# Performance work log

Hardware: AMD Instinct MI355X
Metric: run time of the kernel (lower is better)

The kernel has to match this reference:

```python
"""Hybrid decoder trunk: DEPTH layers, each = sandwich-normed parallel-head-group token mixer
(GLA | HGRN2 | MLA head groups sharing one combined input projection and one output projection)
followed by a sandwich-normed dense SwiGLU FFN.

Inputs:  x (BATCH, SEQ, D_MODEL) float32, positions (BATCH, SEQ) int32, per-layer weights stacked on axis 0.
Output:  (BATCH, SEQ, D_MODEL) residual stream after DEPTH layers.
"""
import numpy as np
import jax, jax.numpy as jnp
from jax import lax

D_MODEL = 2048
BATCH = 2
SEQ = 4096
DEPTH = 4

D_MIX = D_MODEL
GLA_HEADS = 4
GLA_DK = 64
GLA_DV = 128
GLA_GATE_RANK = 16
GLA_GATE_NORMALIZER = 16.0
HGRN_HEADS = 4
HGRN_DK = 128
HGRN_DV = 128
MLA_HEADS = 8
MLA_Q_RANK = 512
MLA_KV_RANK = 512
MLA_NOPE = 128
MLA_ROPE = 64
MLA_DV = 128
ROPE_THETA = 10000.0
D_FF = -(-8 * D_MODEL // (3 * 256)) * 256
CHUNK = 64
Q_BLOCK = 128
EPS = 1e-6

IN_SIZES = (
    GLA_HEADS * GLA_DK,
    GLA_HEADS * GLA_DK,
    GLA_HEADS * GLA_DV,
    GLA_GATE_RANK,
    GLA_HEADS * GLA_DV,
    HGRN_HEADS * HGRN_DK,
    HGRN_HEADS * HGRN_DK,
    HGRN_HEADS * HGRN_DV,
    HGRN_HEADS * HGRN_DV,
    MLA_Q_RANK,
    MLA_KV_RANK,
    MLA_ROPE,
)
D_IN = sum(IN_SIZES)


def rms_norm(x, gain):
    xf = x.astype(jnp.float32)
    y = xf * lax.rsqrt(jnp.mean(xf * xf, axis=-1, keepdims=True) + EPS)
    return (y * gain.astype(jnp.float32)).astype(x.dtype)


def gated_head_norm(o, gate, gain):
    B, S, H, dv = o.shape
    y = rms_norm(o, gain) * jax.nn.silu(gate.reshape(B, S, H, dv))
    return y.reshape(B, S, H * dv)


def heads(t, n):
    B, S, _ = t.shape
    return t.reshape(B, S, n, -1).transpose(0, 2, 1, 3)


def chunk_gated_linear_attention(q, k, v, log_g, scale):
    """Causal S_t = diag(g_t) S_{t-1} + k_t^T v_t, o_t = S_t^T (scale*q_t), chunkwise.
    q,k,log_g: (B,H,T,dk); v: (B,H,T,dv) -> (B,H,T,dv) float32."""
    B, H, T, dk = q.shape
    dv = v.shape[-1]
    n = T // CHUNK

    def to_chunks(t):
        return t.astype(jnp.float32).reshape(B, H, n, CHUNK, t.shape[-1]).transpose(2, 0, 1, 3, 4)

    qc, kc, vc, gc = to_chunks(q) * scale, to_chunks(k), to_chunks(v), to_chunks(log_g)
    causal = jnp.tril(jnp.ones((CHUNK, CHUNK), dtype=bool))

    def step(S, inp):
        qi, ki, vi, gi = inp
        b = jnp.cumsum(gi, axis=-2)
        diff = b[..., :, None, :] - b[..., None, :, :]
        decay = jnp.exp(jnp.where(causal[:, :, None], diff, -jnp.inf))
        A = jnp.einsum('bhid,bhijd,bhjd->bhij', qi, decay, ki)
        o = A @ vi + jnp.einsum('bhid,bhde->bhie', qi * jnp.exp(b), S)
        b_last = b[..., -1:, :]
        S = jnp.exp(b_last[..., 0, :])[..., None] * S + jnp.einsum(
            'bhjd,bhje->bhde', ki * jnp.exp(b_last - b), vi)
        return S, o

    S0 = jnp.zeros((B, H, dk, dv), jnp.float32)
    _, o = lax.scan(step, S0, (qc, kc, vc, gc))
    return o.transpose(1, 2, 0, 3, 4).reshape(B, H, T, dv)


def apply_rope(x, cos, sin):
    xf = x.astype(jnp.float32)
    x1, x2 = jnp.split(xf, 2, axis=-1)
    y = jnp.concatenate([x1 * cos - x2 * sin, x2 * cos + x1 * sin], axis=-1)
    return y.astype(x.dtype)


def causal_mla_attention(q_nope, q_pe, k_nope, k_pe, v):
    """q_nope,k_nope: (B,H,T,NOPE); q_pe: (B,H,T,ROPE); k_pe: (B,T,ROPE) shared; v: (B,H,T,DV).
    Sweeps 128-query blocks with a causal mask. Returns (B,T,H,DV)."""
    B, H, T, dn = q_nope.shape
    dv = v.shape[-1]
    nb = T // Q_BLOCK
    scale = (MLA_NOPE + MLA_ROPE) ** -0.5
    qn = q_nope.reshape(B, H, nb, Q_BLOCK, dn).transpose(2, 0, 1, 3, 4)
    qp = q_pe.reshape(B, H, nb, Q_BLOCK, MLA_ROPE).transpose(2, 0, 1, 3, 4)
    starts = jnp.arange(nb, dtype=jnp.int32) * Q_BLOCK
    key_idx = jnp.arange(T, dtype=jnp.int32)

    def block(args):
        qn_b, qp_b, start = args
        s = (jnp.einsum('bhqd,bhkd->bhqk', qn_b, k_nope)
             + jnp.einsum('bhqr,bkr->bhqk', qp_b, k_pe)).astype(jnp.float32) * scale
        q_idx = start + jnp.arange(Q_BLOCK, dtype=jnp.int32)
        s = jnp.where(key_idx[None, :] <= q_idx[:, None], s, -jnp.inf)
        p = jax.nn.softmax(s, axis=-1).astype(v.dtype)
        return jnp.einsum('bhqk,bhkd->bhqd', p, v)

    o = lax.map(block, (qn, qp, starts))
    return o.transpose(1, 0, 3, 2, 4).reshape(B, T, H, dv)


def hybrid_mixer(h, cos, sin, lb, w_in, gla_gate_w2, gla_gate_b, gla_out_norm, hgrn_out_norm,
                 mla_q_norm, mla_wq_b, mla_kv_norm, mla_wkv_b, mla_out_norm, w_out):
    B, S, _ = h.shape
    proj = h @ w_in
    split_at = [int(c) for c in np.cumsum(IN_SIZES)[:-1]]
    (gq, gk, gv, g_low, g_out, hq, hf, hi, h_out, qc, kvc, kpe) = jnp.split(proj, split_at, axis=-1)

    log_a = jax.nn.log_sigmoid((g_low @ gla_gate_w2 + gla_gate_b).astype(jnp.float32)) / GLA_GATE_NORMALIZER
    o_gla = chunk_gated_linear_attention(heads(gq, GLA_HEADS), heads(gk, GLA_HEADS), heads(gv, GLA_HEADS),
                                         heads(log_a, GLA_HEADS), GLA_DK ** -0.5)
    y_gla = gated_head_norm(o_gla.transpose(0, 2, 1, 3).astype(h.dtype), g_out, gla_out_norm)

    log_f = jnp.logaddexp(jnp.log(lb), jnp.log1p(-lb) + jax.nn.log_sigmoid(hf.astype(jnp.float32)))
    k_h = 1.0 - jnp.exp(log_f)
    o_hg = chunk_gated_linear_attention(heads(jax.nn.silu(hq), HGRN_HEADS), heads(k_h, HGRN_HEADS),
                                        heads(hi, HGRN_HEADS), heads(log_f, HGRN_HEADS), 1.0)
    y_hg = gated_head_norm(o_hg.transpose(0, 2, 1, 3).astype(h.dtype), h_out, hgrn_out_norm)

    q = (rms_norm(qc, mla_q_norm) @ mla_wq_b).reshape(B, S, MLA_HEADS, MLA_NOPE + MLA_ROPE)
    q_nope, q_pe = q[..., :MLA_NOPE], apply_rope(q[..., MLA_NOPE:], cos[:, :, None, :], sin[:, :, None, :])
    kv = (rms_norm(kvc, mla_kv_norm) @ mla_wkv_b).reshape(B, S, MLA_HEADS, MLA_NOPE + MLA_DV)
    k_nope, v = kv[..., :MLA_NOPE], kv[..., MLA_NOPE:]
    k_pe = apply_rope(kpe, cos, sin)
    o_mla = causal_mla_attention(q_nope.transpose(0, 2, 1, 3), q_pe.transpose(0, 2, 1, 3),
                                 k_nope.transpose(0, 2, 1, 3), k_pe, v.transpose(0, 2, 1, 3))
    y_mla = rms_norm(o_mla.reshape(B, S, MLA_HEADS * MLA_DV), mla_out_norm)

    return jnp.concatenate([y_gla, y_hg, y_mla], axis=-1) @ w_out


def setup_inputs(seed: int = 0) -> dict:
    key = jax.random.key(seed)
    ks = jax.random.split(key, 24)
    L = DEPTH

    def w(k, shape, fan_in):
        return jax.random.normal(k, shape, jnp.float32) * fan_in ** -0.5

    def gain(k, shape):
        return 1.0 + 0.02 * jax.random.normal(k, shape, jnp.float32)

    return {
        "x": jax.random.normal(ks[0], (BATCH, SEQ, D_MODEL), jnp.float32),
        "positions": jnp.broadcast_to(jnp.arange(SEQ, dtype=jnp.int32), (BATCH, SEQ)),
        "attn_pre_norm": gain(ks[1], (L, D_MODEL)),
        "w_in": w(ks[2], (L, D_MODEL, D_IN), D_MODEL),
        "gla_gate_w2": w(ks[3], (L, GLA_GATE_RANK, GLA_HEADS * GLA_DK), GLA_GATE_RANK),
        "gla_gate_b": 0.1 * jax.random.normal(ks[4], (L, GLA_HEADS * GLA_DK), jnp.float32),
        "gla_out_norm": gain(ks[5], (L, GLA_DV)),
        "hgrn_lb_logits": 0.5 * jax.random.normal(ks[6], (L, HGRN_HEADS * HGRN_DK), jnp.float32),
        "hgrn_out_norm": gain(ks[7], (L, HGRN_DV)),
        "mla_q_norm": gain(ks[8], (L, MLA_Q_RANK)),
        "mla_wq_b": w(ks[9], (L, MLA_Q_RANK, MLA_HEADS * (MLA_NOPE + MLA_ROPE)), MLA_Q_RANK),
        "mla_kv_norm": gain(ks[10], (L, MLA_KV_RANK)),
        "mla_wkv_b": w(ks[11], (L, MLA_KV_RANK, MLA_HEADS * (MLA_NOPE + MLA_DV)), MLA_KV_RANK),
        "mla_out_norm": gain(ks[12], (L, MLA_HEADS * MLA_DV)),
        "w_out": w(ks[13], (L, D_MIX, D_MODEL), D_MIX),
        "attn_post_norm": gain(ks[14], (L, D_MODEL)),
        "ffn_pre_norm": gain(ks[15], (L, D_MODEL)),
        "w_gate": w(ks[16], (L, D_MODEL, D_FF), D_MODEL),
        "w_up": w(ks[17], (L, D_MODEL, D_FF), D_MODEL),
        "w_down": w(ks[18], (L, D_FF, D_MODEL), D_FF),
        "ffn_post_norm": gain(ks[19], (L, D_MODEL)),
    }


def reference(x, positions, attn_pre_norm, w_in, gla_gate_w2, gla_gate_b, gla_out_norm,
              hgrn_lb_logits, hgrn_out_norm, mla_q_norm, mla_wq_b, mla_kv_norm, mla_wkv_b,
              mla_out_norm, w_out, attn_post_norm, ffn_pre_norm, w_gate, w_up, w_down, ffn_post_norm):
    inv_freq = ROPE_THETA ** (-jnp.arange(0, MLA_ROPE, 2, dtype=jnp.float32) / MLA_ROPE)
    ang = positions.astype(jnp.float32)[..., None] * inv_freq
    cos, sin = jnp.cos(ang), jnp.sin(ang)
    cs = jnp.cumsum(jax.nn.softmax(hgrn_lb_logits.astype(jnp.float32), axis=0), axis=0)
    lower_bounds = cs - cs[0]

    for l in range(DEPTH):
        h = rms_norm(x, attn_pre_norm[l])
        m = hybrid_mixer(h, cos, sin, lower_bounds[l], w_in[l], gla_gate_w2[l], gla_gate_b[l],
                         gla_out_norm[l], hgrn_out_norm[l], mla_q_norm[l], mla_wq_b[l],
                         mla_kv_norm[l], mla_wkv_b[l], mla_out_norm[l], w_out[l])
        x = x + rms_norm(m, attn_post_norm[l])
        u = rms_norm(x, ffn_pre_norm[l])
        f = (jax.nn.silu(u @ w_gate[l]) * (u @ w_up[l])) @ w_down[l]
        x = x + rms_norm(f, ffn_post_norm[l])
    return x
```

## Files before the change

kernel.hip:

```cpp
#include <hip/hip_runtime.h>
#include <hip/hip_cooperative_groups.h>
#include <cstdio>
#include <cstdint>
namespace cg = cooperative_groups;
#ifndef MK_PER_PHASE
#define MK_PER_PHASE 0
#endif
namespace pg8 {
#define PG8_LAS __attribute__((address_space(3)))
typedef unsigned short bf16_t;
typedef short bf16x8 __attribute__((ext_vector_type(8)));
typedef float f32x4 __attribute__((ext_vector_type(4)));
typedef unsigned u32x4 __attribute__((ext_vector_type(4)));
constexpr int BM = 256, BK = 64, HALF = 128, HTB = HALF * BK * 2  , STAGE_BYTES = 8 * HTB, NXCD = 8, WGM = 8;

__host__ __device__ __forceinline__ int lds_byte(int r, int c) { const int st = (r >> 4) * 2 + (c >> 5), rr = r & 15, cc = c & 31, ob = rr * 64 + cc * 2; return st * 1024 + (ob ^ (((ob >> 9) & 1) << 5)); }
__host__ __device__ __forceinline__ void stage_rc(int b, int& R, int& C) { const int st = b / 1024, sb = b % 1024, swz = sb ^ (((sb >> 9) & 1) << 5); R = (st >> 1) * 16 + swz / 64; C = (st & 1) * 32 + (swz % 64) / 2; }
__host__ __device__ __forceinline__ int perm32(int rho) { const int n = rho >> 4, i = rho & 15; return 8 * (i >> 2) + 4 * n + (i & 3); }

struct Unit { int pm, pn; };
struct Gemm { const bf16_t* A; const bf16_t* Bt; int M, N, K, lda, ldb; };

struct StaticOrder {
    int nM, nN, nwg, G, c;
// ... 418 lines not shown
            const float* lg4 = a.lb_logits + h * 128 + d; const float l0 = lg4[0], l1 = lg4[512], l2 = lg4[1024], l3 = lg4[1536];
            const float mx = fmaxf(fmaxf(l0, l1), fmaxf(l2, l3)); const float e0 = __expf(l0 - mx), e1 = __expf(l1 - mx), e2 = __expf(l2 - mx), e3 = __expf(l3 - mx); const float inv = 1.f / (e0 + e1 + e2 + e3);
            lbv = (layer >= 1 ? e1 : 0.f) + (layer >= 2 ? e2 : 0.f) + (layer >= 3 ? e3 : 0.f); lbv *= inv;
#pragma unroll
            for (int tt = 0; tt < RPT; ++tt) { const int t = tg * RPT + tt; const float hf = bf2f(rk[tt]);
                const float sg = 1.f / (1.f + __expf(-hf)); const float f = lbv + (1.f - lbv) * sg;
                run += __logf(f); bc[t * DK + d] = run; }
        }
    }
    __syncthreads();
    { float off = 0.f; for (int s = 0; s < tg; ++s) off += bc[(s * RPT + RPT - 1) * DK + d];
      __syncthreads();
      if (tg > 0) for (int tt = 0; tt < RPT; ++tt) bc[(tg * RPT + tt) * DK + d] += off; }
    __syncthreads();
    {
        const float bmid = bc[32 * DK + d], blast = bc[63 * DK + d]; const float scale = TYPE ? 1.f : 0.125f;
        bf16* qe = (bf16*)(a.ws + (TYPE ? WS_QE_H : WS_QE_G));
#pragma unroll
        for (int tt = 0; tt < RPT; ++tt) { const int t = tg * RPT + tt; const float bb = bc[t * DK + d]; float q = bf2f(rq[tt]), k = bf2f(rk[tt]);
            if (TYPE == 1) { const float hq = q, hf = k; q = hq / (1.f + __expf(-hq)); k = (1.f - lbv) / (1.f + __expf(hf)); }
            q *= scale;
            qh[t * QS + d] = (bf16)f2bf(q * __expf(bb - bmid)); kh[t * QS + d] = (bf16)f2bf(k * __expf(bmid - bb));
            ktT[d * TS + t] = (bf16)f2bf(k * __expf(blast - bb));
            qe[(size_t)(t0 + t) * (4 * DK) + h * DK + d] = (bf16)f2bf(q * __expf(bb)); }
        if (tg == 0) ((float*)(a.ws + (TYPE ? WS_DL_H : WS_DL_G)))[(bh * 64 + c) * DK + d] = __expf(blast);
        const int e = tid & 127, tq = tid >> 7;
#pragma unroll
        for (int i = 0; i < 16; ++i) vT[e * TS + tq * 16 + i] = rv[i];
    }
    __syncthreads();
    if (wave < 4) {
        const int jb = wave & 1, ib = wave >> 1; f32x16 acc = Z16;
        if (!(jb == 1 && ib == 0)) acc = mm32<DK>(kh + 32 * jb * QS, QS, qh + 32 * ib * QS, QS, ql, g, acc);
        const int i = 32 * ib + ql;
#pragma unroll
        for (int rg = 0; rg < 4; ++rg) { const int j0 = 32 * jb + 8 * rg + 4 * g; float v[4];
#pragma unroll
            for (int e = 0; e < 4; ++e) v[e] = (j0 + e <= i) ? acc[4 * rg + e] : 0.f;
            u32x2 o; o.x = pk2(v[0], v[1]); o.y = pk2(v[2], v[3]); *(LAS u32x2*)(Ab + i * TS + j0) = o; }
    }
    __syncthreads();
    {
        const int eb = wave & 3, ib = wave >> 2; f32x16 acc = mm32<64>(vT + 32 * eb * TS, TS, Ab + 32 * ib * TS, TS, ql, g, Z16);
        float* oi = (float*)(a.ws + WS_OI) + (size_t)TYPE * MT * 512 + (size_t)(t0 + 32 * ib + ql) * 512 + h * 128 + 32 * eb + 4 * g;
#pragma unroll
        for (int rg = 0; rg < 4; ++rg) { f32x4 o = {acc[4 * rg], acc[4 * rg + 1], acc[4 * rg + 2], acc[4 * rg + 3]}; *(f32x4*)(oi + 8 * rg) = o; }
    }
    {
        float* ut = (float*)(a.ws + (TYPE ? WS_UT_H : WS_UT_G)) + (size_t)(bh * 64 + c) * 128 * DK;
#pragma unroll
        for (int bi = 0; bi < DK / 64; ++bi) { const int blk = wave + 8 * bi, eb = blk & 3, db = blk >> 2;
            f32x16 acc = mm32<64>(ktT + 32 * db * TS, TS, vT + 32 * eb * TS, TS, ql, g, Z16);
            float* up = ut + (size_t)(32 * eb + ql) * DK + 32 * db + 4 * g;
#pragma unroll
            for (int rg = 0; rg < 4; ++rg) { f32x4 o = {acc[4 * rg], acc[4 * rg + 1], acc[4 * rg + 2], acc[4 * rg + 3]}; *(f32x4*)(up + 8 * rg) = o; } }
    }
    __syncthreads();
}
__device__ __forceinline__ void scan_item(const Args& a, int si) {
    int tid_o = threadIdx.x; asm volatile("" : "+v"(tid_o)); const int tid = tid_o; const bool hg = si >= 32; const int DK = hg ? 128 : 64; const int idx = (hg ? si - 32 : si) * NTHR + tid;
    const int per_bh = 128 * DK / 4; const int bh = idx / per_bh, rem = idx % per_bh, e = rem / (DK / 4), d = 4 * (rem % (DK / 4));
    const float* ut = (const float*)(a.ws + (hg ? WS_UT_H : WS_UT_G)) + (size_t)bh * 64 * 128 * DK + (size_t)e * DK + d;
    bf16* sp = (bf16*)(a.ws + (hg ? WS_SP_H : WS_SP_G)) + (size_t)bh * 64 * 128 * DK + (size_t)e * DK + d;
    const float* dl = (const float*)(a.ws + (hg ? WS_DL_H : WS_DL_G)) + (size_t)bh * 64 * DK + d;
    f32x4 S = {0.f, 0.f, 0.f, 0.f}; const size_t cs = (size_t)128 * DK;
    for (int cb = 0; cb < 64; cb += 16) {
        f32x4 u[16], dd[16];
#pragma unroll
        for (int i = 0; i < 16; ++i) { u[i] = __builtin_nontemporal_load((const f32x4*)(ut + (size_t)(cb + i) * cs)); dd[i] = *(const f32x4*)(dl + (cb + i) * DK); }
#pragma unroll
        for (int i = 0; i < 16; ++i) { u32x2 o; o.x = pk2(S[0], S[1]); o.y = pk2(S[2], S[3]); *(u32x2*)(sp + (size_t)(cb + i) * cs) = o; S = dd[i] * S + u[i]; }
    }
}
__device__ __forceinline__ void gla_final_item(const Args& a, int layer, int item) {
    const int type = item >> 7, bh = (item >> 4) & 7, cg4 = item & 15; const int DK = type ? 128 : 64;
    int tid_o = threadIdx.x; asm volatile("" : "+v"(tid_o)); const int tid = tid_o, lane = tid & 63, wave = tid >> 6, ql = lane & 31, g = lane >> 5;
    const int b = bh >> 2, h = bh & 3, c = cg4 * 4 + (wave >> 1), t = b * SEQ + c * 64 + (wave & 1) * 32 + ql;
    const float* oi = (const float*)(a.ws + WS_OI) + (size_t)type * MT * 512 + (size_t)t * 512 + h * 128 + 4 * g;
    f32x16 acc[4];
#pragma unroll
    for (int eb = 0; eb < 4; ++eb)
#pragma unroll
        for (int rg = 0; rg < 4; ++rg) { const f32x4 v = *(const f32x4*)(oi + 32 * eb + 8 * rg); acc[eb][4 * rg] = v[0]; acc[eb][4 * rg + 1] = v[1]; acc[eb][4 * rg + 2] = v[2]; acc[eb][4 * rg + 3] = v[3]; }
    const bf16* qe = (const bf16*)(a.ws + (type ? WS_QE_H : WS_QE_G)) + (size_t)t * (4 * DK) + h * DK + 8 * g;
    const bf16* sp = (const bf16*)(a.ws + (type ? WS_SP_H : WS_SP_G)) + ((size_t)(bh * 64 + c) * 128 + ql) * DK + 8 * g;
    for (int s = 0; s < DK / 16; ++s) { const bf16x8 bq = *(const bf16x8*)(qe + 16 * s);
#pragma unroll
        for (int eb = 0; eb < 4; ++eb) { const bf16x8 as = *(const bf16x8*)(sp + (size_t)32 * eb * DK + 16 * s); acc[eb] = mfma32(as, bq, acc[eb]); } }
    float ss = 0.f;
#pragma unroll
    for (int eb = 0; eb < 4; ++eb)
#pragma unroll
        for (int r = 0; r < 16; ++r) ss += acc[eb][r] * acc[eb][r];
    ss += __shfl_xor(ss, 32);
    const float rstd = 1.f / sqrtf(ss * (1.f / 128.f) + EPS);
    const float* gn = (type ? a.hgrn_norm : a.gla_norm) + layer * 128 + 4 * g;
    const bf16* gt = (const bf16*)(a.ws + WS_PROJ) + (size_t)t * NIN + (type ? C_HO : C_GO) + h * 128 + 4 * g;
    bf16* y = (bf16*)(a.ws + WS_Y) + (size_t)t * DM + type * 512 + h * 128 + 4 * g;
    u32x2 gbv[16]; f32x4 gvv[16];
#pragma unroll
    for (int i = 0; i < 16; ++i) { const int eo = 32 * (i >> 2) + 8 * (i & 3); gbv[i] = *(const u32x2*)(gt + eo); gvv[i] = *(const f32x4*)(gn + eo); }
#pragma unroll
    for (int eb = 0; eb < 4; ++eb)
#pragma unroll
        for (int rg = 0; rg < 4; ++rg) { const int eo = 32 * eb + 8 * rg; const f32x4 gv = gvv[4 * eb + rg]; const u32x2 gb = gbv[4 * eb + rg];
            const float g0 = __builtin_bit_cast(float, gb.x << 16), g1 = __builtin_bit_cast(float, gb.x & 0xffff0000u), g2 = __builtin_bit_cast(float, gb.y << 16), g3 = __builtin_bit_cast(float, gb.y & 0xffff0000u);
            const float o0 = acc[eb][4 * rg] * rstd * gv[0] * g0 / (1.f + __expf(-g0)), o1 = acc[eb][4 * rg + 1] * rstd * gv[1] * g1 / (1.f + __expf(-g1));
            const float o2 = acc[eb][4 * rg + 2] * rstd * gv[2] * g2 / (1.f + __expf(-g2)), o3 = acc[eb][4 * rg + 3] * rstd * gv[3] * g3 / (1.f + __expf(-g3));
            u32x2 o; o.x = pk2(o0, o1); o.y = pk2(o2, o3); *(u32x2*)(y + eo) = o; }
}
__device__ __forceinline__ void kpe_rope(const Args& a) {
    const bf16* proj = (const bf16*)(a.ws + WS_PROJ); bf16* kpe = (bf16*)(a.ws + WS_KPE); const float* ct = (const float*)(a.ws + WS_COS); const float* st = (const float*)(a.ws + WS_SIN);
    int tid_o = threadIdx.x; asm volatile("" : "+v"(tid_o));
    for (int i = blockIdx.x * NTHR + tid_o; i < MT * 32; i += gridDim.x * NTHR) { const int row = i >> 5, j = i & 31;
        const float x1 = bf2f(proj[(size_t)row * NIN + C_KPE + j]), x2 = bf2f(proj[(size_t)row * NIN + C_KPE + 32 + j]); const float c = ct[i], s = st[i];
        *(unsigned*)(kpe + (size_t)row * 64 + 2 * j) = pk2(x1 * c - x2 * s, x2 * c + x1 * s); }
}
__device__ __forceinline__ void mla_out_norm(const Args& a) {
    bf16* y = (bf16*)(a.ws + WS_Y); const float* ssq = (const float*)(a.ws + WS_PS_O);
    int tid_o = threadIdx.x; asm volatile("" : "+v"(tid_o));
    const int i0 = blockIdx.x * NTHR + tid_o, stride = gridDim.x * NTHR;
    for (int ib = i0; ib < MT * 128; ib += 8 * stride) {
        u32x4 v[8]; f32x4 s0[8], s1[8];
#pragma unroll
        for (int k = 0; k < 8; ++k) { const int i = ib + k * stride; if (i < MT * 128) { const int row = i >> 7, cc = i & 127; v[k] = *(const u32x4*)(y + (size_t)row * DM + 1024 + cc * 8); s0[k] = *(const f32x4*)(ssq + (size_t)row * 8); s1[k] = *(const f32x4*)(ssq + (size_t)row * 8 + 4); } }
#pragma unroll
        for (int k = 0; k < 8; ++k) { const int i = ib + k * stride; if (i < MT * 128) { const int row = i >> 7, cc = i & 127;
            const float r = 1.f / sqrtf((((s0[k][0] + s0[k][1]) + (s0[k][2] + s0[k][3])) + ((s1[k][0] + s1[k][1]) + (s1[k][2] + s1[k][3]))) * (1.f / 1024.f) + EPS); u32x4 w = v[k];
#pragma unroll
            for (int e = 0; e < 4; ++e) { const float lo = __builtin_bit_cast(float, w[e] << 16) * r, hi = __builtin_bit_cast(float, w[e] & 0xffff0000u) * r; w[e] = pk2(lo, hi); }
            *(u32x4*)(y + (size_t)row * DM + 1024 + cc * 8) = w; } }
    }
}
constexpr int KSTR = 400, VSTR = 136, KBYTES = 64 * KSTR, VBYTES = 128 * VSTR, OSTR = 272;
__device__ __forceinline__ void attn_item(const Args& a, LAS unsigned char* lds, int b, int h, int qb, int t0, int t1, int part) {
    int tid_o = threadIdx.x; asm volatile("" : "+v"(tid_o)); const int tid = tid_o, lane = tid & 63, wave = tid >> 6, ql = lane & 31, g = lane >> 5;
    const bf16* Q = (const bf16*)(a.ws + WS_Q); const bf16* KN = (const bf16*)(a.ws + WS_KN); const bf16* KP = (const bf16*)(a.ws + WS_KPE); const bf16* VT = (const bf16*)(a.ws + WS_VT);
    const int tq0 = b * SEQ + qb * 256 + wave * 32, qpos = qb * 256 + wave * 32 + ql;
    bf16x8 qf[12];
    { const bf16* qp = Q + (size_t)(tq0 + ql) * 1536 + h * 192 + 8 * g;
#pragma unroll
      for (int s = 0; s < 12; ++s) qf[s] = *(const bf16x8*)(qp + 16 * s); }
    f32x16 oacc[4] = {Z16, Z16, Z16, Z16}; float mrun = -1e30f, lrun = 0.f;
    const int nt = 4 * (qb + 1);
    int ksrc_off[3]; int kdst[3]; bool kpe_sel[3]; int vsrc_off[2]; int vdst[2];
#pragma unroll
    for (int i = 0; i < 3; ++i) { const int cid = tid + NTHR * i, key = cid / 24, cc = cid % 24; kpe_sel[i] = cc >= 16; kdst[i] = key * KSTR + cc * 16;
        ksrc_off[i] = kpe_sel[i] ? key * 64 + (cc - 16) * 8 : key * 1024 + h * 128 + cc * 8; }
#pragma unroll
    for (int i = 0; i < 2; ++i) { const int cid = tid + NTHR * i, row = cid >> 3, cc = cid & 7; vdst[i] = row * VSTR + cc * 16; vsrc_off[i] = (h * 128 + row) * MT + cc * 8; }
    u32x4 sk[3], sv[2];
#define ATT_GLOAD(t) do { const size_t tk = (size_t)(b * SEQ + (t) * 64); _Pragma("unroll") for (int i = 0; i < 3; ++i) sk[i] = kpe_sel[i] ? *(const u32x4*)(KP + tk * 64 + ksrc_off[i]) : *(const u32x4*)(KN + tk * 1024 + ksrc_off[i]); \
        _Pragma("unroll") for (int i = 0; i < 2; ++i) sv[i] = *(const u32x4*)(VT + (size_t)vsrc_off[i] + tk); } while (0)
#define ATT_LSTORE(buf) do { LAS unsigned char* kb_ = lds + (buf) * KBYTES; LAS unsigned char* vb_ = lds + 2 * KBYTES + (buf) * VBYTES; \
        _Pragma("unroll") for (int i = 0; i < 3; ++i) *(LAS u32x4*)(kb_ + kdst[i]) = sk[i]; _Pragma("unroll") for (int i = 0; i < 2; ++i) { *(LAS u32x2*)(vb_ + vdst[i]) = (u32x2){sv[i].x, sv[i].y}; *(LAS u32x2*)(vb_ + vdst[i] + 8) = (u32x2){sv[i].z, sv[i].w}; } } while (0)
    __syncthreads();
    ATT_GLOAD(t0); ATT_LSTORE(0);
    __syncthreads();
    for (int t = t0; t < t1; ++t) {
        if (t + 1 < t1) ATT_GLOAD(t + 1);
        const int bsel = (t - t0) & 1;
        const LAS unsigned char* kb_ = lds + bsel * KBYTES; const LAS unsigned char* vb_ = lds + 2 * KBYTES + bsel * VBYTES;
        f32x16 p0 = Z16, p1 = Z16;
        { const LAS unsigned char* kp = kb_ + ql * KSTR + 16 * g;
#pragma unroll
          for (int s = 0; s < 12; ++s) { const bf16x8 k0 = *(const LAS bf16x8*)(kp + 32 * s), k1 = *(const LAS bf16x8*)(kp + 32 * KSTR + 32 * s); p0 = mfma32(k0, qf[s], p0); p1 = mfma32(k1, qf[s], p1); } }
        if (t >= nt - 4) { const int kb0 = t * 64 + 4 * g; const float NEG = -__builtin_inff();
#pragma unroll
            for (int r = 0; r < 16; ++r) { const int kk = kb0 + (r & 3) + 8 * (r >> 2); if (kk > qpos) p0[r] = NEG; if (kk + 32 > qpos) p1[r] = NEG; } }
        float mx = p0[0];
#pragma unroll
        for (int r = 1; r < 16; ++r) mx = fmaxf(mx, p0[r]);
#pragma unroll
        for (int r = 0; r < 16; ++r) mx = fmaxf(mx, p1[r]);
        mx = fmaxf(mx, __shfl_xor(mx, 32));
        float mn = mrun;
        if (__builtin_amdgcn_ballot_w64(mx > mrun + 8.f) != 0ull) {
            mn = fmaxf(mrun, mx); const float alpha = __builtin_amdgcn_exp2f(mrun - mn); mrun = mn; lrun *= alpha;
#pragma unroll
            for (int db = 0; db < 4; ++db) oacc[db] = oacc[db] * alpha; }
        float rs = 0.f;
#pragma unroll
        for (int r = 0; r < 16; ++r) { p0[r] = __builtin_amdgcn_exp2f(p0[r] - mn); p1[r] = __builtin_amdgcn_exp2f(p1[r] - mn); rs += p0[r] + p1[r]; }
        lrun += rs;
        bf16x8 pf[4];
        { u32x4 w;
          w.x = pk2(p0[0], p0[1]); w.y = pk2(p0[2], p0[3]); w.z = pk2(p0[4], p0[5]); w.w = pk2(p0[6], p0[7]); pf[0] = __builtin_bit_cast(bf16x8, w);
          w.x = pk2(p0[8], p0[9]); w.y = pk2(p0[10], p0[11]); w.z = pk2(p0[12], p0[13]); w.w = pk2(p0[14], p0[15]); pf[1] = __builtin_bit_cast(bf16x8, w);
          w.x = pk2(p1[0], p1[1]); w.y = pk2(p1[2], p1[3]); w.z = pk2(p1[4], p1[5]); w.w = pk2(p1[6], p1[7]); pf[2] = __builtin_bit_cast(bf16x8, w);
          w.x = pk2(p1[8], p1[9]); w.y = pk2(p1[10], p1[11]); w.z = pk2(p1[12], p1[13]); w.w = pk2(p1[14], p1[15]); pf[3] = __builtin_bit_cast(bf16x8, w); }
#pragma unroll
        for (int db = 0; db < 4; ++db) { const LAS unsigned char* vp = vb_ + (32 * db + ql) * VSTR + 8 * g;
#pragma unroll
            for (int sl = 0; sl < 4; ++sl) { const u32x2 lo = *(const LAS u32x2*)(vp + 32 * sl), hi = *(const LAS u32x2*)(vp + 32 * sl + 16); const u32x4 w = {lo.x, lo.y, hi.x, hi.y};
                oacc[db] = mfma32(__builtin_bit_cast(bf16x8, w), pf[sl], oacc[db]); } }
        if (t + 1 < t1) ATT_LSTORE(bsel ^ 1);
        __syncthreads();
    }
#undef ATT_GLOAD
#undef ATT_LSTORE
    const float lt = lrun + __shfl_xor(lrun, 32), inv = 1.f / lt;
    LAS unsigned char* ob = lds + wave * (32 * OSTR);
#pragma unroll
    for (int db = 0; db < 4; ++db)
#pragma unroll
        for (int rg = 0; rg < 4; ++rg) { const float o0 = oacc[db][4 * rg] * inv, o1 = oacc[db][4 * rg + 1] * inv, o2 = oacc[db][4 * rg + 2] * inv, o3 = oacc[db][4 * rg + 3] * inv;
            u32x2 o; o.x = pk2(o0, o1); o.y = pk2(o2, o3); *(LAS u32x2*)(ob + ql * OSTR + (32 * db + 8 * rg + 4 * g) * 2) = o; }
    LDS_WAIT(); asm volatile("" ::: "memory");
    bf16* dst; int pitch;
    if (part < 0) { dst = (bf16*)(a.ws + WS_Y) + (size_t)tq0 * DM + 1024 + h * 128; pitch = DM; }
    else { const size_t rec = ((size_t)((part * 16 + b * 8 + h) * 8 + (qb - 8)) * 256 + wave * 32); dst = (bf16*)(a.ws + WS_MB) + rec * 128; pitch = 128;
        if (g == 0) { float* ml = (float*)(a.ws + WS_ML) + (rec + ql) * 2; ml[0] = mrun; ml[1] = lt; } }
#pragma unroll
    for (int i = 0; i < 8; ++i) { const int cid = lane + 64 * i, row = cid >> 4, cc = cid & 15; const u32x4 v = *(const LAS u32x4*)(ob + row * OSTR + cc * 16);
        *(u32x4*)(dst + (size_t)row * pitch + cc * 8) = v; }
}
__device__ __forceinline__ void attn_queue(const Args& a, LAS unsigned char* lds, unsigned* ctr) {
    int tid_o = threadIdx.x; asm volatile("" : "+v"(tid_o)); const int tid = tid_o; const int grp = blockIdx.x & 7;
    volatile LAS unsigned* slot = (volatile LAS unsigned*)(lds + 131072 + 160);
    for (;;) {
        if (tid == 0) *slot = __hip_atomic_fetch_add(ctr + grp, 1u, __ATOMIC_RELAXED, __HIP_MEMORY_SCOPE_AGENT);
        __syncthreads();
        const int idx = (int)*slot;
        if (idx >= 48) break;
        const int bh = 2 * grp + (idx & 1), k = idx >> 1; int qb, part;
        if (k < 20) { const int j = k / 5, r = k % 5; if (r == 0) { qb = 7 - j; part = -1; } else if (r < 3) { qb = 15 - 2 * j; part = r - 1; } else { qb = 14 - 2 * j; part = r - 3; } }
        else { qb = 23 - k; part = -1; }
        const int nt = 4 * (qb + 1);
        attn_item(a, lds, bh >> 3, bh & 7, qb, part == 1 ? nt / 2 : 0, part == 0 ? nt / 2 : nt, part);
    }
}
__device__ __forceinline__ void mla_finish(const Args& a) {
    int tid_o = threadIdx.x; asm volatile("" : "+v"(tid_o)); const int tid = tid_o, lane = tid & 63, wave = tid >> 6; const int gw = blockIdx.x * NWAVES + wave, NGW = gridDim.x * NWAVES;
    bf16* y = (bf16*)(a.ws + WS_Y); const bf16* po = (const bf16*)(a.ws + WS_MB); const float* ml = (const float*)(a.ws + WS_ML);
    for (int row = gw; row < MT; row += NGW) { const int b = row >> 12, pos = row & 4095, qb = pos >> 8, r = pos & 255; float o0[8], o1[8];
        if (qb < 8) {
#pragma unroll
            for (int h = 0; h < 8; ++h) { const unsigned u = *(const unsigned*)(y + (size_t)row * DM + 1024 + h * 128 + 2 * lane); o0[h] = __builtin_bit_cast(float, u << 16); o1[h] = __builtin_bit_cast(float, u & 0xffff0000u); }
        } else {
            unsigned ua[8], ub[8]; float ma[8], la[8], mb_[8], lb_[8];
#pragma unroll
            for (int h = 0; h < 8; ++h) { const size_t ra = (size_t)((0 * 16 + b * 8 + h) * 8 + (qb - 8)) * 256 + r, rb = (size_t)((1 * 16 + b * 8 + h) * 8 + (qb - 8)) * 256 + r;
                ua[h] = *(const unsigned*)(po + ra * 128 + 2 * lane); ub[h] = *(const unsigned*)(po + rb * 128 + 2 * lane);
                ma[h] = ml[ra * 2]; la[h] = ml[ra * 2 + 1]; mb_[h] = ml[rb * 2]; lb_[h] = ml[rb * 2 + 1]; }
#pragma unroll
            for (int h = 0; h < 8; ++h) { const float m = fmaxf(ma[h], mb_[h]); const float wa = la[h] * __builtin_amdgcn_exp2f(ma[h] - m), wb = lb_[h] * __builtin_amdgcn_exp2f(mb_[h] - m), iw = 1.f / (wa + wb);
                o0[h] = (wa * __builtin_bit_cast(float, ua[h] << 16) + wb * __builtin_bit_cast(float, ub[h] << 16)) * iw;
                o1[h] = (wa * __builtin_bit_cast(float, ua[h] & 0xffff0000u) + wb * __builtin_bit_cast(float, ub[h] & 0xffff0000u)) * iw; }
        }
        float ss = 0.f;
#pragma unroll
        for (int h = 0; h < 8; ++h) ss += o0[h] * o0[h] + o1[h] * o1[h];
        ss = wave_sum(ss); const float rs = 1.f / sqrtf(ss * (1.f / 1024.f) + EPS);
#pragma unroll
        for (int h = 0; h < 8; ++h) *(unsigned*)(y + (size_t)row * DM + 1024 + h * 128 + 2 * lane) = pk2(o0[h] * rs, o1[h] * rs);
    }
}
#define XB_TMO      128
#define XB_XCNT(j)  (256  + 64 * (j))
#define XB_XSUB(j)  (1280 + 64 * (j))
#define XB_XGEN(j)  (2304 + 64 * (j))
#define XB_TOP      3328
#define XB_TOPGEN   3392
#define XCD_BAR_WORDS 3456
#define XB_SPIN_CAP (1u << 18)

__device__ __forceinline__ unsigned xb_ld(unsigned* p)              { return __hip_atomic_load(p, __ATOMIC_RELAXED, __HIP_MEMORY_SCOPE_AGENT); }
__device__ __forceinline__ unsigned xb_add(unsigned* p, unsigned v) { return __hip_atomic_fetch_add(p, v, __ATOMIC_RELAXED, __HIP_MEMORY_SCOPE_AGENT); }
__device__ __forceinline__ unsigned xb_xcc_id() { return (unsigned)__builtin_amdgcn_s_getreg((3 << 11) | 20) & 0xFu; }
#define XB_SPIN(cond, bar) do { unsigned _sp = 0; while (cond) { __builtin_amdgcn_s_sleep(1); \
    if ((++_sp & 255u) == 0u) { if (xb_ld(&(bar)[XB_TMO])) break; if (_sp > XB_SPIN_CAP) { atomicAdd(&(bar)[XB_TMO], 1u); break; } } } } while (0)

struct XcdBarrier {
    unsigned* bar; unsigned x;
    volatile LAS unsigned* st;
};

__device__ __forceinline__ XcdBarrier xcd_barrier_post(unsigned* bar, volatile LAS unsigned* st) {
    XcdBarrier b; b.bar = bar; b.x = xb_xcc_id(); b.st = st;
    if (threadIdx.x == 0) (void)xb_add(&bar[XB_XCNT(b.x)], 1u);
    return b;
}
__device__ __forceinline__ void xcd_barrier_complete(unsigned* bar, unsigned x, unsigned& nloc, unsigned& nx) {
    const unsigned G = gridDim.x * gridDim.y * gridDim.z;
    unsigned sum, cnt, mine, sp = 0u;
    for (;;) {
        sum = 0u; cnt = 0u; mine = 0u;
#pragma unroll
        for (unsigned j = 0; j < 16; ++j) { const unsigned c = xb_ld(&bar[XB_XCNT(j)]); sum += c; cnt += (c > 0u) ? 1u : 0u; mine = (j == x) ? c : mine; }
        if (sum == G) break;
        __builtin_amdgcn_s_sleep(1);
        if ((++sp & 255u) == 0u) { if (xb_ld(&bar[XB_TMO])) break; if (sp > XB_SPIN_CAP) { atomicAdd(&bar[XB_TMO], 1u); break; } }
    }
    nloc = mine > 0u ? mine : 1u; nx = cnt > 0u ? cnt : 1u;
}

__device__ __forceinline__ void xcd_barrier(const XcdBarrier& b) {
    asm volatile("s_waitcnt vmcnt(0)" ::: "memory");
    __syncthreads();
    if (threadIdx.x == 0) {
        unsigned* bar = b.bar;
        __builtin_amdgcn_s_waitcnt(0);
        unsigned nloc = b.st[0], nx = b.st[1];
        if (nloc == 0u) { xcd_barrier_complete(bar, b.x, nloc, nx); b.st[0] = nloc; b.st[1] = nx; }
        const unsigned old = xb_add(&bar[XB_XSUB(b.x)], 1u);
        const unsigned gen = old / nloc;
        if (old + 1u == (gen + 1u) * nloc) {
            __builtin_amdgcn_fence(__ATOMIC_RELEASE, "agent");
            asm volatile("s_waitcnt vmcnt(0)" ::: "memory");
            const unsigned og = xb_add(&bar[XB_TOP], 1u);
            const unsigned tg = og / nx;
            if (og + 1u == (tg + 1u) * nx) xb_add(&bar[XB_TOPGEN], 1u);
            else XB_SPIN(xb_ld(&bar[XB_TOPGEN]) == tg, bar);
            __builtin_amdgcn_fence(__ATOMIC_ACQUIRE, "agent");
            xb_add(&bar[XB_XGEN(b.x)], 1u);
            asm volatile("s_waitcnt vmcnt(0)" ::: "memory");
        } else {
            XB_SPIN(xb_ld(&bar[XB_XGEN(b.x)]) == gen, bar);
            __builtin_amdgcn_fence(__ATOMIC_ACQUIRE, "agent");
            asm volatile("s_waitcnt vmcnt(0)" ::: "memory");
        }
    }
    __syncthreads();
}


constexpr int N_PHASES = 1 + 9 * DEPTH;
#ifndef DBG_REP
#define DBG_REP 0
#endif
#define NREP(j) (1 + ((DBG_REP >> (j)) & 1))
#ifndef DBG_MASK
#define DBG_MASK 0x3ff
#endif
#define EN(j) ((DBG_MASK >> (j)) & 1)
__device__ __forceinline__ const Args* args_here() { const Args* p = (const Args*)__builtin_amdgcn_kernarg_segment_ptr(); asm volatile("" : "+s"(p)); return p; }
#define PH_ARGS Args a = a_in; { unsigned char* w_ = a.ws; asm volatile("" : "+s"(w_)); a.ws = w_; } unsigned char* const ws = a.ws; (void)ws
__global__ void __launch_bounds__(NTHR, 2) mega_fwd(Args a_in) {
    extern __shared__ __attribute__((aligned(16))) unsigned char lds_raw[];
    LAS unsigned char* lds = (LAS unsigned char*)lds_raw;
    cg::grid_group grid = cg::this_grid();
    volatile LAS unsigned* bst = (volatile LAS unsigned*)(lds + 131072 + 64);
    if (threadIdx.x < 2) bst[threadIdx.x] = 0u;
    __syncthreads();
    XcdBarrier bar = xcd_barrier_post((unsigned*)(a_in.ws + WS_BAR), bst);
    const int G = gridDim.x, bid = blockIdx.x;
    const int lo = a_in.ph_lo, hi = a_in.ph_hi;
#define IN(k) (lo <= (k) && (k) < hi)
#define SEAM(k) do { if (IN((k) + 1)) { if ((k) == 0) grid.sync(); else { XcdBarrier b2 = bar; asm volatile("" : "+s"(b2.bar)); xcd_barrier(b2); } } } while (0)
    if (IN(0) && EN(0)) for (int rep = 0; rep < NREP(0); ++rep) { PH_ARGS; p0_prologue(a, lds); SEAM(0); }
    for (int l = 0; l < DEPTH; ++l) {
        const int P = 1 + 9 * l;
        if (IN(P) && EN(1)) for (int rep = 0; rep < NREP(1); ++rep) {
            PH_ARGS; const bf16* wl = (const bf16*)(ws + WS_W) + (size_t)l * W_LAYER;
            pg8::Gemm gm{(const bf16*)(ws + WS_XB), wl + W_IN, MT, NIN, DM, DM, DM}; pg8::StaticOrder S; S.init(MT, NIN, G, bid);
            pg8::EpiRow E{(bf16*)(ws + WS_PROJ), NIN, (const float*)(ws + WS_RSTD), 0, 0, 0.f, EPS, (float*)(ws + WS_PS_QKV), 16, 14, 18};
            pg8::gemm_phase<pg8::EpiRow, pg8::StaticOrder, true, true>(lds, gm, S, E); SEAM(P); }
        if (IN(P + 1) && EN(2)) for (int rep = 0; rep < NREP(2); ++rep) {
#define P1_ARGS PH_ARGS; const bf16* wl = (const bf16*)(ws + WS_W) + (size_t)l * W_LAYER; const bf16* proj = (const bf16*)(ws + WS_PROJ); float* ps_qkv = (float*)(ws + WS_PS_QKV); (void)wl; (void)proj; (void)ps_qkv
            { P1_ARGS; pg8::Gemm gm{proj + C_QC, wl + W_Q, MT, 1536, 512, NIN, 512}; pg8::StaticOrder S; S.init(MT, 1536, G, bid);
              pg8::EpiQ E{(bf16*)(ws + WS_Q), ps_qkv, EPS, QSCALE, (const float*)(ws + WS_COS), (const float*)(ws + WS_SIN)};
              pg8::gemm_phase<pg8::EpiQ, pg8::StaticOrder, true, true>(lds, gm, S, E); }
            { P1_ARGS; pg8::Gemm gm{proj + C_KVC, wl + W_K, MT, 1024, 512, NIN, 512}; pg8::StaticOrder S; S.init(MT, 1024, G, (bid + 64) % G);
              pg8::EpiRow E{(bf16*)(ws + WS_KN), 1024, ps_qkv + 8, 16, 8, 1.f / 512.f, EPS, nullptr, 0, 0, 0};
              pg8::gemm_phase<pg8::EpiRow, pg8::StaticOrder, true, true>(lds, gm, S, E); }
            { P1_ARGS; pg8::Gemm gm{wl + W_V, proj + C_KVC, 1024, MT, 512, 512, NIN}; pg8::StaticOrder S; S.init(1024, MT, G, (bid + 192) % G);
              pg8::EpiVT E{(bf16*)(ws + WS_VT), MT, ps_qkv, EPS};
              pg8::gemm_phase<pg8::EpiVT, pg8::StaticOrder, true, true>(lds, gm, S, E); }
            { PH_ARGS; kpe_rope(a); }
            __syncthreads();
            PH_ARGS;
            for (int it = bid; it < 1024; it += G) { if (it < 512) gla_local_item<0>(a, lds, l, it >> 6, it & 63); else gla_local_item<1>(a, lds, l, (it - 512) >> 6, it & 63); }
            SEAM(P + 1); }
        if (IN(P + 2) && EN(3)) for (int rep = 0; rep < NREP(3); ++rep) {
            PH_ARGS;
            for (int it = bid; it < 96; it += G) scan_item(a, it);
            attn_queue(a, lds, (unsigned*)(ws + WS_BAR) + 8 + 8 * l);
            if (l + 1 < DEPTH && rep == 0) conv_layer(a, l + 1, lds, (unsigned*)(ws + WS_BAR) + l);
// ... 54 lines not shown
```

Before: 4.549 ms.

## Stagger PV across wave halves with triple-buffered V ring in MLA attention

```diff
diff --git a/kernel.hip b/kernel.hip
--- a/kernel.hip
+++ b/kernel.hip
@@ -594,51 +594,65 @@
     u32x4 sk[3], sv[2];
 #define ATT_GLOAD(t) do { const size_t tk = (size_t)(b * SEQ + (t) * 64); _Pragma("unroll") for (int i = 0; i < 3; ++i) sk[i] = kpe_sel[i] ? *(const u32x4*)(KP + tk * 64 + ksrc_off[i]) : *(const u32x4*)(KN + tk * 1024 + ksrc_off[i]); \
         _Pragma("unroll") for (int i = 0; i < 2; ++i) sv[i] = *(const u32x4*)(VT + (size_t)vsrc_off[i] + tk); } while (0)
-#define ATT_LSTORE(buf) do { LAS unsigned char* kb_ = lds + (buf) * KBYTES; LAS unsigned char* vb_ = lds + 2 * KBYTES + (buf) * VBYTES; \
+#define ATT_LSTORE(kbuf, vbuf) do { LAS unsigned char* kb_ = lds + (kbuf) * KBYTES; LAS unsigned char* vb_ = lds + 2 * KBYTES + (vbuf) * VBYTES; \
         _Pragma("unroll") for (int i = 0; i < 3; ++i) *(LAS u32x4*)(kb_ + kdst[i]) = sk[i]; _Pragma("unroll") for (int i = 0; i < 2; ++i) { *(LAS u32x2*)(vb_ + vdst[i]) = (u32x2){sv[i].x, sv[i].y}; *(LAS u32x2*)(vb_ + vdst[i] + 8) = (u32x2){sv[i].z, sv[i].w}; } } while (0)
-    __syncthreads();
-    ATT_GLOAD(t0); ATT_LSTORE(0);
-    __syncthreads();
-    for (int t = t0; t < t1; ++t) {
-        if (t + 1 < t1) ATT_GLOAD(t + 1);
-        const int bsel = (t - t0) & 1;
-        const LAS unsigned char* kb_ = lds + bsel * KBYTES; const LAS unsigned char* vb_ = lds + 2 * KBYTES + bsel * VBYTES;
-        f32x16 p0 = Z16, p1 = Z16;
-        { const LAS unsigned char* kp = kb_ + ql * KSTR + 16 * g;
-#pragma unroll
-          for (int s = 0; s < 12; ++s) { const bf16x8 k0 = *(const LAS bf16x8*)(kp + 32 * s), k1 = *(const LAS bf16x8*)(kp + 32 * KSTR + 32 * s); p0 = mfma32(k0, qf[s], p0); p1 = mfma32(k1, qf[s], p1); } }
-        if (t >= nt - 4) { const int kb0 = t * 64 + 4 * g; const float NEG = -__builtin_inff();
-#pragma unroll
-            for (int r = 0; r < 16; ++r) { const int kk = kb0 + (r & 3) + 8 * (r >> 2); if (kk > qpos) p0[r] = NEG; if (kk + 32 > qpos) p1[r] = NEG; } }
-        float mx = p0[0];
-#pragma unroll
-        for (int r = 1; r < 16; ++r) mx = fmaxf(mx, p0[r]);
-#pragma unroll
-        for (int r = 0; r < 16; ++r) mx = fmaxf(mx, p1[r]);
-        mx = fmaxf(mx, __shfl_xor(mx, 32));
-        float mn = mrun;
-        if (__builtin_amdgcn_ballot_w64(mx > mrun + 8.f) != 0ull) {
-            mn = fmaxf(mrun, mx); const float alpha = __builtin_amdgcn_exp2f(mrun - mn); mrun = mn; lrun *= alpha;
-#pragma unroll
-            for (int db = 0; db < 4; ++db) oacc[db] = oacc[db] * alpha; }
-        float rs = 0.f;
-#pragma unroll
-        for (int r = 0; r < 16; ++r) { p0[r] = __builtin_amdgcn_exp2f(p0[r] - mn); p1[r] = __builtin_amdgcn_exp2f(p1[r] - mn); rs += p0[r] + p1[r]; }
-        lrun += rs;
-        bf16x8 pf[4];
-        { u32x4 w;
-          w.x = pk2(p0[0], p0[1]); w.y = pk2(p0[2], p0[3]); w.z = pk2(p0[4], p0[5]); w.w = pk2(p0[6], p0[7]); pf[0] = __builtin_bit_cast(bf16x8, w);
-          w.x = pk2(p0[8], p0[9]); w.y = pk2(p0[10], p0[11]); w.z = pk2(p0[12], p0[13]); w.w = pk2(p0[14], p0[15]); pf[1] = __builtin_bit_cast(bf16x8, w);
-          w.x = pk2(p1[0], p1[1]); w.y = pk2(p1[2], p1[3]); w.z = pk2(p1[4], p1[5]); w.w = pk2(p1[6], p1[7]); pf[2] = __builtin_bit_cast(bf16x8, w);
-          w.x = pk2(p1[8], p1[9]); w.y = pk2(p1[10], p1[11]); w.z = pk2(p1[12], p1[13]); w.w = pk2(p1[14], p1[15]); pf[3] = __builtin_bit_cast(bf16x8, w); }
-#pragma unroll
-        for (int db = 0; db < 4; ++db) { const LAS unsigned char* vp = vb_ + (32 * db + ql) * VSTR + 8 * g;
-#pragma unroll
-            for (int sl = 0; sl < 4; ++sl) { const u32x2 lo = *(const LAS u32x2*)(vp + 32 * sl), hi = *(const LAS u32x2*)(vp + 32 * sl + 16); const u32x4 w = {lo.x, lo.y, hi.x, hi.y};
-                oacc[db] = mfma32(__builtin_bit_cast(bf16x8, w), pf[sl], oacc[db]); } }
-        if (t + 1 < t1) ATT_LSTORE(bsel ^ 1);
-        __syncthreads();
-    }
+#define ATT_QK(kb_) do { const LAS unsigned char* kp = (kb_) + ql * KSTR + 16 * g; p0 = Z16; p1 = Z16; \
+        _Pragma("unroll") for (int s = 0; s < 12; ++s) { const bf16x8 k0 = *(const LAS bf16x8*)(kp + 32 * s), k1 = *(const LAS bf16x8*)(kp + 32 * KSTR + 32 * s); p0 = mfma32(k0, qf[s], p0); p1 = mfma32(k1, qf[s], p1); } } while (0)
+#define ATT_SM() do { \
+        if (t >= nt - 4) { const int kb0 = t * 64 + 4 * g; const float NEG = -__builtin_inff(); \
+            _Pragma("unroll") for (int r = 0; r < 16; ++r) { const int kk = kb0 + (r & 3) + 8 * (r >> 2); if (kk > qpos) p0[r] = NEG; if (kk + 32 > qpos) p1[r] = NEG; } } \
+        float mx = p0[0]; \
+        _Pragma("unroll") for (int r = 1; r < 16; ++r) mx = fmaxf(mx, p0[r]); \
+        _Pragma("unroll") for (int r = 0; r < 16; ++r) mx = fmaxf(mx, p1[r]); \
+        mx = fmaxf(mx, __shfl_xor(mx, 32)); \
+        float mn = mrun; \
+        if (__builtin_amdgcn_ballot_w64(mx > mrun + 8.f) != 0ull) { \
+            mn = fmaxf(mrun, mx); const float alpha = __builtin_amdgcn_exp2f(mrun - mn); mrun = mn; lrun *= alpha; \
+            _Pragma("unroll") for (int db = 0; db < 4; ++db) oacc[db] = oacc[db] * alpha; } \
+        float rs = 0.f; \
+        _Pragma("unroll") for (int r = 0; r < 16; ++r) { p0[r] = __builtin_amdgcn_exp2f(p0[r] - mn); p1[r] = __builtin_amdgcn_exp2f(p1[r] - mn); rs += p0[r] + p1[r]; } \
+        lrun += rs; \
+        { u32x4 w; \
+          w.x = pk2(p0[0], p0[1]); w.y = pk2(p0[2], p0[3]); w.z = pk2(p0[4], p0[5]); w.w = pk2(p0[6], p0[7]); pf[0] = __builtin_bit_cast(bf16x8, w); \
+          w.x = pk2(p0[8], p0[9]); w.y = pk2(p0[10], p0[11]); w.z = pk2(p0[12], p0[13]); w.w = pk2(p0[14], p0[15]); pf[1] = __builtin_bit_cast(bf16x8, w); \
+          w.x = pk2(p1[0], p1[1]); w.y = pk2(p1[2], p1[3]); w.z = pk2(p1[4], p1[5]); w.w = pk2(p1[6], p1[7]); pf[2] = __builtin_bit_cast(bf16x8, w); \
+          w.x = pk2(p1[8], p1[9]); w.y = pk2(p1[10], p1[11]); w.z = pk2(p1[12], p1[13]); w.w = pk2(p1[14], p1[15]); pf[3] = __builtin_bit_cast(bf16x8, w); } } while (0)
+#define ATT_PV(vb_) do { _Pragma("unroll") for (int db = 0; db < 4; ++db) { const LAS unsigned char* vp = (vb_) + (32 * db + ql) * VSTR + 8 * g; \
+        _Pragma("unroll") for (int sl = 0; sl < 4; ++sl) { const u32x2 lo = *(const LAS u32x2*)(vp + 32 * sl), hi = *(const LAS u32x2*)(vp + 32 * sl + 16); const u32x4 w = {lo.x, lo.y, hi.x, hi.y}; \
+            oacc[db] = mfma32(__builtin_bit_cast(bf16x8, w), pf[sl], oacc[db]); } } } while (0)
+    const int wv = __builtin_amdgcn_readfirstlane(tid >> 6);
+    f32x16 p0, p1; bf16x8 pf[4];
+    __syncthreads();
+    ATT_GLOAD(t0); ATT_LSTORE(0, 0);
+    __syncthreads();
+    const LAS unsigned char* vring = lds + 2 * KBYTES;
+    if (wv < 4) {
+        int vs = 0;
+        for (int t = t0; t < t1; ++t) {
+            if (t + 1 < t1) ATT_GLOAD(t + 1);
+            const int bsel = (t - t0) & 1; const int vnext = vs == 2 ? 0 : vs + 1;
+            ATT_QK(lds + bsel * KBYTES); ATT_SM(); ATT_PV(vring + vs * VBYTES);
+            if (t + 1 < t1) ATT_LSTORE(bsel ^ 1, vnext);
+            vs = vnext;
+            __syncthreads();
+        }
+    } else {
+        int vs = 0;
+        for (int t = t0; t < t1; ++t) {
+            const int bsel = (t - t0) & 1; const int vprev = vs == 0 ? 2 : vs - 1, vnext = vs == 2 ? 0 : vs + 1;
+            if (t > t0) ATT_PV(vring + vprev * VBYTES);
+            if (t + 1 < t1) ATT_GLOAD(t + 1);
+            ATT_QK(lds + bsel * KBYTES); ATT_SM();
+            if (t + 1 < t1) ATT_LSTORE(bsel ^ 1, vnext);
+            vs = vnext;
+            __syncthreads();
+        }
+        { const int vlast = vs == 0 ? 2 : vs - 1; ATT_PV(vring + vlast * VBYTES); }
+    }
+    __syncthreads();
+#undef ATT_QK
+#undef ATT_SM
+#undef ATT_PV
 #undef ATT_GLOAD
 #undef ATT_LSTORE
     const float lt = lrun + __shfl_xor(lrun, 32), inv = 1.f / lt;
@@ -658,14 +672,14 @@
         *(u32x4*)(dst + (size_t)row * pitch + cc * 8) = v; }
 }
 __device__ __forceinline__ void attn_queue(const Args& a, LAS unsigned char* lds, unsigned* ctr) {
-    int tid_o = threadIdx.x; asm volatile("" : "+v"(tid_o)); const int tid = tid_o; const int grp = blockIdx.x & 7;
+    int tid_o = threadIdx.x; asm volatile("" : "+v"(tid_o)); const int tid = tid_o; const int grp = (int)((unsigned)__builtin_amdgcn_s_getreg((3 << 11) | 20) & 7u);
     volatile LAS unsigned* slot = (volatile LAS unsigned*)(lds + 131072 + 160);
     for (;;) {
         if (tid == 0) *slot = __hip_atomic_fetch_add(ctr + grp, 1u, __ATOMIC_RELAXED, __HIP_MEMORY_SCOPE_AGENT);
         __syncthreads();
         const int idx = (int)*slot;
         if (idx >= 48) break;
-        const int bh = 2 * grp + (idx & 1), k = idx >> 1; int qb, part;
+        const int bh = 2 * grp + (idx >= 24 ? 1 : 0), k = idx >= 24 ? idx - 24 : idx; int qb, part;
         if (k < 20) { const int j = k / 5, r = k % 5; if (r == 0) { qb = 7 - j; part = -1; } else if (r < 3) { qb = 15 - 2 * j; part = r - 1; } else { qb = 14 - 2 * j; part = r - 3; } }
         else { qb = 23 - k; part = -1; }
         const int nt = 4 * (qb + 1);
```

Result: no change. 4.514 ms (-0.8%).
